# Kernel tuning notes

Measured on AMD Instinct MI355X. Metric: run time of the kernel, lower is better.

The kernel has to match this reference:

```python
"""One post-norm (DeepNorm) hybrid decoder layer with two parallel causal token mixers.

Each layer: one combined input projection of the residual stream x, whose columns are split into
  * mixer A: DSA-style sparse attention (lightweight ReLU token indexer -> top-k key selection -> gathered softmax attention)
  * mixer B: differential attention (two softmax maps per head, difference weighted by a learned lambda)
  * a Mamba-style SiLU gate path per branch, and one per-channel sigmoid merge gate per branch.
Branch outputs are gated by SiLU(z), lifted to D_MODEL by per-branch projections, merged with sigmoid gates,
sent through one output projection, then x <- LayerNorm(alpha*x + mix). A Gemma-3n style per-layer input
embedding p[i] is then projected, gated by sigmoid(W x) and added. Both mixers add a T5 learned relative
position bias (32 causal log buckets per head, one table shared by all layers).

Inputs: x (BATCH, SEQ, D_MODEL) f32, p (DEPTH, BATCH, SEQ, 256) f32, stacked per-layer weights, shared rel_bias (32, 12).
Output: (BATCH, SEQ, D_MODEL).
"""
import math
import jax, jax.numpy as jnp
from jax import lax

D_MODEL = 1024
BATCH = 1
SEQ = 16384
DEPTH = 1

A_HEADS = 8
A_HEAD_DIM = 64
A_WIDTH = A_HEADS * A_HEAD_DIM
IDX_HEADS = 8
IDX_DIM = 64
TOPK_MAX = 256
B_HEADS = 4
B_QK_DIM = 64
B_V_DIM = 2 * B_QK_DIM
B_WIDTH = B_HEADS * B_V_DIM
N_BUCKETS = 32
MAX_DISTANCE = 128
N_BIAS_HEADS = A_HEADS + B_HEADS
PLE_DIM = 256
Q_BLOCK = 128
LN_EPS = 1e-5
RMS_EPS = 1e-5
DEEPNORM_ALPHA = (2 * DEPTH) ** 0.25
DEEPNORM_BETA = (8 * DEPTH) ** -0.25

IN_SIZES = (
    A_WIDTH, A_WIDTH, A_WIDTH, A_WIDTH,
    IDX_HEADS * IDX_DIM, IDX_DIM, IDX_HEADS,
    B_HEADS * 2 * B_QK_DIM, B_HEADS * 2 * B_QK_DIM,
    B_WIDTH, B_WIDTH,
    D_MODEL, D_MODEL,
)
IN_COLS = sum(IN_SIZES)


def _split_points():
    pts, acc = [], 0
    for s in IN_SIZES[:-1]:
        acc += s
        pts.append(acc)
    return pts


def _layer_norm(x, g, b):
    xf = x.astype(jnp.float32)
    mu = jnp.mean(xf, axis=-1, keepdims=True)
    var = jnp.mean(jnp.square(xf - mu), axis=-1, keepdims=True)
    return ((xf - mu) * lax.rsqrt(var + LN_EPS) * g.astype(jnp.float32) + b.astype(jnp.float32)).astype(x.dtype)


def _rms_norm(x, g):
    xf = x.astype(jnp.float32)
    ms = jnp.mean(jnp.square(xf), axis=-1, keepdims=True)
    return (xf * lax.rsqrt(ms + RMS_EPS) * g.astype(jnp.float32)).astype(x.dtype)


def _rel_bucket(dist):
    """Causal T5 bucket of distance t - s >= 0: 16 exact buckets, 16 log-spaced up to MAX_DISTANCE."""
    n = jnp.maximum(dist, 0)
    max_exact = N_BUCKETS // 2
    nf = jnp.maximum(n, 1).astype(jnp.float32)
    large = max_exact + (jnp.log(nf / max_exact) / math.log(MAX_DISTANCE / max_exact)
                         * (N_BUCKETS - max_exact)).astype(jnp.int32)
    large = jnp.minimum(large, N_BUCKETS - 1)
    return jnp.where(n < max_exact, n, large)


def _blocks(a):
    """[B, S, ...] -> [S / Q_BLOCK, B, Q_BLOCK, ...]"""
    b, s = a.shape[:2]
    return jnp.moveaxis(a.reshape((b, s // Q_BLOCK, Q_BLOCK) + a.shape[2:]), 1, 0)


def _unblocks(a):
    """[S / Q_BLOCK, B, Q_BLOCK, ...] -> [B, S, ...]"""
    a = jnp.moveaxis(a, 0, 1)
    return a.reshape((a.shape[0], a.shape[1] * a.shape[2]) + a.shape[3:])


def _dsa_mixer(q, k, v, qi, ki, wi, bias_by_dist):
    """DSA sparse attention.
    q, k, v: [B, L, HA, DA]; qi: [B, L, HI, DI]; ki: [B, L, DI]; wi: [B, L, HI]; bias_by_dist: [L, HA].
    I[t,s] = sum_h w[t,h] * relu(q_idx[t,h] . k_idx[s]); each query keeps the top-k causal keys
    (shared by all heads) and attends over the gathered keys."""
    L = q.shape[1]
    topk = min(TOPK_MAX, L // 4)
    key_pos = jnp.arange(L)
    t0s = jnp.arange(L // Q_BLOCK) * Q_BLOCK

    def block(args):
        qb, qib, wib, t0 = args
        tq = t0 + jnp.arange(Q_BLOCK)
        dots = jnp.einsum('bqhd,bsd->bqhs', qib, ki).astype(jnp.float32) * (IDX_DIM ** -0.5)
        score = jnp.einsum('bqh,bqhs->bqs', wib.astype(jnp.float32) * (IDX_HEADS ** -0.5), jax.nn.relu(dots))
        causal = key_pos[None, :] <= tq[:, None]
        score = jnp.where(causal[None], score, -jnp.inf)
        _, idx = lax.top_k(score, topk)
        k_sel = jax.vmap(lambda kk, ii: kk[ii])(k, idx)
        v_sel = jax.vmap(lambda vv, ii: vv[ii])(v, idx)
        dist = tq[None, :, None] - idx
        valid = dist >= 0
        bias = bias_by_dist[jnp.maximum(dist, 0)]
        logits = (jnp.einsum('bqhd,bqkhd->bqhk', qb, k_sel).astype(jnp.float32) * (A_HEAD_DIM ** -0.5)
                  + jnp.swapaxes(bias, -1, -2).astype(jnp.float32))
        logits = jnp.where(valid[:, :, None, :], logits, -jnp.inf)
        probs = jax.nn.softmax(logits, axis=-1)
        return jnp.einsum('bqhk,bqkhd->bqhd', probs.astype(v.dtype), v_sel)

    out = lax.map(block, (_blocks(q), _blocks(qi), _blocks(wi), t0s))
    return _unblocks(out)


def _diff_mixer(q, k, v, lam, bias_by_dist):
    """Causal differential attention, swept over 128-query blocks.
    q, k: [B, L, HB, 2, DQ]; v: [B, L, HB, DV]; lam: scalar; bias_by_dist: [L, HB].
    out = (softmax(q1 k1^T + b) - lam * softmax(q2 k2^T + b)) v"""
    L = q.shape[1]
    key_pos = jnp.arange(L)
    t0s = jnp.arange(L // Q_BLOCK) * Q_BLOCK

    def block(args):
        qb, t0 = args
        tq = t0 + jnp.arange(Q_BLOCK)
        dist = tq[:, None] - key_pos[None, :]
        bias = jnp.moveaxis(bias_by_dist[jnp.maximum(dist, 0)], -1, 0)
        logits = (jnp.einsum('bqhmd,bshmd->bhmqs', qb, k).astype(jnp.float32) * (B_QK_DIM ** -0.5)
                  + bias[None, :, None].astype(jnp.float32))
        logits = jnp.where(dist >= 0, logits, -jnp.inf)
        probs = jax.nn.softmax(logits, axis=-1)
        attn = probs[:, :, 0] - lam * probs[:, :, 1]
        return jnp.einsum('bhqs,bshe->bqhe', attn.astype(v.dtype), v)

    out = lax.map(block, (_blocks(q), t0s))
    return _unblocks(out)


def setup_inputs(seed: int = 0) -> dict:
    key = jax.random.key(seed)
    ks = jax.random.split(key, 14)
    f32 = jnp.float32
    x = jax.random.normal(ks[0], (BATCH, SEQ, D_MODEL), f32)
    p = jax.random.normal(ks[1], (DEPTH, BATCH, SEQ, PLE_DIM), f32)
    w_in = jax.random.normal(ks[2], (DEPTH, D_MODEL, IN_COLS), f32) * D_MODEL ** -0.5
    w_pa = jax.random.normal(ks[3], (DEPTH, A_WIDTH, D_MODEL), f32) * A_WIDTH ** -0.5
    w_pb = jax.random.normal(ks[4], (DEPTH, B_WIDTH, D_MODEL), f32) * B_WIDTH ** -0.5
    w_o = jax.random.normal(ks[5], (DEPTH, D_MODEL, D_MODEL), f32) * (D_MODEL ** -0.5 * DEEPNORM_BETA)
    lambda_qk = jax.random.normal(ks[6], (DEPTH, 4, B_QK_DIM), f32) * 0.1
    subln_w = 1.0 + 0.01 * jax.random.normal(ks[7], (DEPTH, B_V_DIM), f32)
    ln_g = 1.0 + 0.01 * jax.random.normal(ks[8], (DEPTH, D_MODEL), f32)
    ln_b = 0.01 * jax.random.normal(ks[9], (DEPTH, D_MODEL), f32)
    w_ple = jax.random.normal(ks[10], (DEPTH, PLE_DIM, D_MODEL), f32) * (PLE_DIM ** -0.5 * 0.5)
    w_ple_gate = jax.random.normal(ks[11], (DEPTH, D_MODEL, D_MODEL), f32) * D_MODEL ** -0.5
    rel_bias = jax.random.normal(ks[12], (N_BUCKETS, N_BIAS_HEADS), f32) * 0.5
    return {"x": x, "p": p, "w_in": w_in, "w_pa": w_pa, "w_pb": w_pb, "w_o": w_o,
            "lambda_qk": lambda_qk, "subln_w": subln_w, "ln_g": ln_g, "ln_b": ln_b,
            "w_ple": w_ple, "w_ple_gate": w_ple_gate, "rel_bias": rel_bias}


def reference(x, p, w_in, w_pa, w_pb, w_o, lambda_qk, subln_w, ln_g, ln_b, w_ple, w_ple_gate, rel_bias):
    b, L, _ = x.shape
    split_pts = _split_points()
    bias_by_dist = rel_bias[_rel_bucket(jnp.arange(L))]
    bias_a = bias_by_dist[:, :A_HEADS]
    bias_b = bias_by_dist[:, A_HEADS:]
    for i in range(DEPTH):
        h = x @ w_in[i]
        (a_q, a_k, a_v, a_z, i_q, i_k, i_w,
         b_q, b_k, b_v, b_z, g_a, g_b) = jnp.split(h, split_pts, axis=-1)

        o_a = _dsa_mixer(a_q.reshape(b, L, A_HEADS, A_HEAD_DIM),
                         a_k.reshape(b, L, A_HEADS, A_HEAD_DIM),
                         a_v.reshape(b, L, A_HEADS, A_HEAD_DIM),
                         i_q.reshape(b, L, IDX_HEADS, IDX_DIM), i_k, i_w, bias_a)
        y_a = o_a.reshape(b, L, A_WIDTH) * jax.nn.silu(a_z)

        lam_init = 0.8 - 0.6 * math.exp(-0.3 * i)
        lq = lambda_qk[i].astype(jnp.float32)
        lam = jnp.exp(jnp.sum(lq[0] * lq[1])) - jnp.exp(jnp.sum(lq[2] * lq[3])) + lam_init
        o_b = _diff_mixer(b_q.reshape(b, L, B_HEADS, 2, B_QK_DIM),
                          b_k.reshape(b, L, B_HEADS, 2, B_QK_DIM),
                          b_v.reshape(b, L, B_HEADS, B_V_DIM), lam, bias_b)
        o_b = _rms_norm(o_b, subln_w[i]) * (1.0 - lam_init)
        y_b = o_b.reshape(b, L, B_WIDTH) * jax.nn.silu(b_z)

        merged = jax.nn.sigmoid(g_a) * (y_a @ w_pa[i]) + jax.nn.sigmoid(g_b) * (y_b @ w_pb[i])
        mix = merged @ w_o[i]

        x = _layer_norm(DEEPNORM_ALPHA * x + mix, ln_g[i], ln_b[i])
        x = x + jax.nn.sigmoid(x @ w_ple_gate[i]) * (p[i] @ w_ple[i])
    return x
```

## Files before the change

### kernel.hip

```cpp
#include <hip/hip_runtime.h>
#include <hip/hip_cooperative_groups.h>
#include <cstdint>
#include <cstdio>

typedef unsigned short bf16_t;
typedef unsigned u32x4 __attribute__((ext_vector_type(4)));
typedef unsigned u32x2 __attribute__((ext_vector_type(2)));

constexpr int L = 16384, DM = 1024, PLE = 256;
constexpr int IN_COLS = 6728;
constexpr int NTOK = 2816;
constexpr int C_AQ = 0, C_AK = 512, C_BQ = 1024, C_BK = 1536, C_IQ = 2048, C_IK = 2560, C_IW = 2624;
constexpr int WT_TOK = 0, WT_VT = 2816, WT_Z = 3840, WT_G = 4864, WT_ROWS = 6912;
constexpr float ALPHA = 1.18920711500272f;
constexpr float LAM_INIT = 0.2f;

constexpr size_t MiB = 1u << 20;
constexpr size_t WS_CTL = 0;
constexpr size_t WS_BT = 512 * 1024;
constexpr size_t WS_WIN = 1 * MiB;
constexpr size_t WS_WPA = 15 * MiB;
constexpr size_t WS_WPB = 16 * MiB;
constexpr size_t WS_WO = 17 * MiB;
constexpr size_t WS_WGT = 19 * MiB;
// ... 46 lines not shown
__host__ __device__ __forceinline__ int perm32(int rho) { const int n = rho >> 4, i = rho & 15; return 8 * (i >> 2) + 4 * n + (i & 3); }

struct Unit { int pm, pn; };
struct Gemm { const bf16_t* A; const bf16_t* Bt; int M, N, K, lda, ldb; };

struct StaticOrder {
    int nM, nN, nwg, G, c;
    __host__ __device__ void init(int M, int N, int G_, int c_) { nM = M / BM; nN = N / BM; nwg = nM * nN; G = G_; c = c_; }
    __host__ __device__ bool next(int i, Unit& u) const {
        const long L = (long)i * G + c; if (L >= nwg) return false;
        int wgid = (int)L; { const int q = nwg / NXCD, r = nwg % NXCD, xcd = wgid % NXCD, off = wgid / NXCD; wgid = (xcd < r ? xcd * (q + 1) : r * (q + 1) + (xcd - r) * q) + off; }
        const int nig = WGM * nN, gid = wgid / nig, fm = gid * WGM, gsz = (nM - fm) < WGM ? (nM - fm) : WGM;
        u.pm = fm + ((wgid % nig) % gsz); u.pn = (wgid % nig) / gsz; return true;
    }
    __device__ __forceinline__ void a_ready(const Unit&) const {}
    __device__ __forceinline__ void done(const Unit&) const {}
};


typedef float f32x2_t __attribute__((ext_vector_type(2))); typedef __bf16 bf16x2_t __attribute__((ext_vector_type(2)));
__device__ __forceinline__ unsigned cvt_pk_bf16(float lo, float hi) { f32x2_t v = {lo, hi}; bf16x2_t b = __builtin_convertvector(v, bf16x2_t); return __builtin_bit_cast(unsigned, b); }
__device__ __forceinline__ u32x4 pack8(const f32x4 a, const f32x4 b) { u32x4 w; w.x = cvt_pk_bf16(a[0], a[1]); w.y = cvt_pk_bf16(a[2], a[3]); w.z = cvt_pk_bf16(b[0], b[1]); w.w = cvt_pk_bf16(b[2], b[3]); return w; }
__device__ __forceinline__ void unpack8(const u32x4 w, f32x4& a, f32x4& b) {
    a[0] = __uint_as_float(w.x << 16); a[1] = __uint_as_float(w.x & 0xffff0000u); a[2] = __uint_as_float(w.y << 16); a[3] = __uint_as_float(w.y & 0xffff0000u);
    b[0] = __uint_as_float(w.z << 16); b[1] = __uint_as_float(w.z & 0xffff0000u); b[2] = __uint_as_float(w.w << 16); b[3] = __uint_as_float(w.w & 0xffff0000u); }
__device__ __forceinline__ float fsig(float v) { return __builtin_amdgcn_rcpf(1.f + __expf(-v)); }
__device__ __forceinline__ f32x4 sig4(const f32x4 v) { f32x4 r; r[0] = fsig(v[0]); r[1] = fsig(v[1]); r[2] = fsig(v[2]); r[3] = fsig(v[3]); return r; }
#define PG8_EPI_LOOP(...) \
    _Pragma("unroll") for (int ai = 0; ai < 2; ++ai) _Pragma("unroll") for (int m = 0; m < 4; ++m) { const size_t row = (size_t)(u.pm * BM + ai * HALF + wr * 64 + m * 16 + fr); \
    _Pragma("unroll") for (int bj = 0; bj < 2; ++bj) { const int col = u.pn * BM + bj * HALF + wc * 32 + 8 * fq; f32x4 v0 = acc[ai][bj][m][0], v1 = acc[ai][bj][m][1]; __VA_ARGS__ } }
#define PG8_EPI_SIG const f32x4 (&acc)[2][2][4][2], const Unit& u, int wr, int wc, int fr, int fq
struct EpiStoreBf { static constexpr bool PERM = true, AFTER_DRAIN = false; bf16_t* O; int ldc, pad;
    __device__ __forceinline__ void operator()(PG8_EPI_SIG) const { PG8_EPI_LOOP( *(u32x4*)(O + row * ldc + col) = pack8(v0, v1); ) } };
struct EpiVTdual { static constexpr bool PERM = true, AFTER_DRAIN = false; bf16_t* VT; bf16_t* VTOK;
    __device__ __forceinline__ void operator()(PG8_EPI_SIG) const { PG8_EPI_LOOP( const u32x4 w = pack8(v0, v1); *(u32x4*)(VT + row * 16384 + col) = w;
        if (VTOK) { VTOK[(size_t)(col + 0) * 1024 + row] = (bf16_t)(w.x & 0xffff); VTOK[(size_t)(col + 1) * 1024 + row] = (bf16_t)(w.x >> 16); VTOK[(size_t)(col + 2) * 1024 + row] = (bf16_t)(w.y & 0xffff); VTOK[(size_t)(col + 3) * 1024 + row] = (bf16_t)(w.y >> 16);
                    VTOK[(size_t)(col + 4) * 1024 + row] = (bf16_t)(w.z & 0xffff); VTOK[(size_t)(col + 5) * 1024 + row] = (bf16_t)(w.z >> 16); VTOK[(size_t)(col + 6) * 1024 + row] = (bf16_t)(w.w & 0xffff); VTOK[(size_t)(col + 7) * 1024 + row] = (bf16_t)(w.w >> 16); } ) } };
struct EpiZ { static constexpr bool PERM = true, AFTER_DRAIN = false; bf16_t* OAB;
    __device__ __forceinline__ void operator()(PG8_EPI_SIG) const { PG8_EPI_LOOP( u32x4* p = (u32x4*)(OAB + row * 1024 + col); f32x4 o0, o1; unpack8(*p, o0, o1);
        *p = pack8(v0 * sig4(v0) * o0, v1 * sig4(v1) * o1); ) } };
struct EpiG { static constexpr bool PERM = true, AFTER_DRAIN = false; bf16_t* G;
    __device__ __forceinline__ void operator()(PG8_EPI_SIG) const { PG8_EPI_LOOP( *(u32x4*)(G + row * 2048 + col) = pack8(sig4(v0), sig4(v1)); ) } };
struct EpiPA { static constexpr bool PERM = true, AFTER_DRAIN = false; const bf16_t* G; bf16_t* MRG;
    __device__ __forceinline__ void operator()(PG8_EPI_SIG) const { PG8_EPI_LOOP( f32x4 g0, g1; unpack8(*(const u32x4*)(G + row * 2048 + col), g0, g1);
        *(u32x4*)(MRG + row * 1024 + col) = pack8(g0 * v0, g1 * v1); ) } };
struct EpiPB { static constexpr bool PERM = true, AFTER_DRAIN = false; const bf16_t* G; bf16_t* MRG;
    __device__ __forceinline__ void operator()(PG8_EPI_SIG) const { PG8_EPI_LOOP( f32x4 g0, g1, m0, m1; unpack8(*(const u32x4*)(G + row * 2048 + 1024 + col), g0, g1);
        u32x4* p = (u32x4*)(MRG + row * 1024 + col); unpack8(*p, m0, m1); *p = pack8(m0 + g0 * v0, m1 + g1 * v1); ) } };
struct EpiO { static constexpr bool PERM = true, AFTER_DRAIN = false; const float* x; float* PRE;
    __device__ __forceinline__ void operator()(PG8_EPI_SIG) const { PG8_EPI_LOOP( const f32x4 x0 = *(const f32x4*)(x + row * 1024 + col), x1 = *(const f32x4*)(x + row * 1024 + col + 4);
        *(f32x4*)(PRE + row * 1024 + col) = x0 * 1.18920711500272f + v0; *(f32x4*)(PRE + row * 1024 + col + 4) = x1 * 1.18920711500272f + v1; ) } };
struct EpiGate { static constexpr bool PERM = true, AFTER_DRAIN = false; float* out; const bf16_t* PLEO;
    __device__ __forceinline__ void operator()(PG8_EPI_SIG) const { PG8_EPI_LOOP( f32x4 p0, p1; unpack8(*(const u32x4*)(PLEO + row * 1024 + col), p0, p1);
        f32x4* o = (f32x4*)(out + row * 1024 + col); const f32x4 a0 = o[0], a1 = o[1]; o[0] = a0 + sig4(v0) * p0; o[1] = a1 + sig4(v1) * p1; ) } };

template <class Epi, class Sched, bool ALIGN_EPI = false, bool SP2 = false>
__device__ __forceinline__ void gemm_phase(PG8_LAS unsigned char* lds, const Gemm g, const Sched& S, const Epi& E) {
    const int tid = threadIdx.x, wid = __builtin_amdgcn_readfirstlane(tid >> 6), lane = tid & 63, wr = wid >> 2, wc = wid & 3, fr = lane & 15, fq = lane >> 4;
    const int K = g.K, nt = K / BK;
    unsigned voffA[2], voffB[2];
#pragma unroll
    for (int i = 0; i < 2; ++i) { int R, C; stage_rc(tid * 16 + i * 8192, R, C); const int Rb = Epi::PERM ? ((R & ~31) + perm32(R & 31)) : R;
        voffA[i] = (unsigned)(R * g.lda + C) * 2u; voffB[i] = (unsigned)(Rb * g.ldb + C) * 2u; }
    const size_t kstep = (size_t)(BK * 2);
    const size_t hstepA = (size_t)HALF * g.lda * 2, hstepB = (size_t)HALF * g.ldb * 2;
    const size_t tstepA = 2 * hstepA, tstepB = 2 * hstepB;
// ... 82 lines not shown
        for (int a = 0; a < 2; ++a)
#pragma unroll
            for (int b = 0; b < 2; ++b)
#pragma unroll
                for (int m = 0; m < 4; ++m)
#pragma unroll
                    for (int n = 0; n < 2; ++n) acc[a][b][m][n] = (f32x4){0.f, 0.f, 0.f, 0.f};
        cur = nxt; cA = nA; cB = nB; ++ui;
        if constexpr (ALIGN_EPI) { if (wr == 1) PG8_BAR; }
    }
    PG8_WAIT_V(0);
    if constexpr (!ALIGN_EPI) { if (wr == 0) PG8_BAR; }
    PG8_BAR;
    if constexpr (Epi::AFTER_DRAIN) { E.fused(acc, cur, wr, wc, fr, fq, lds, wid, lane); S.done(cur); }
#undef PG8_SA
#undef PG8_SB
#undef PG8_STAGE
#undef PG8_LDA
#undef PG8_LDB
#undef PG8_MMA
#undef PG8_WAIT_V
#undef PG8_WAIT_L
#undef PG8_BAR
#undef PG8_SCHED
}
}

#define LAS __attribute__((address_space(3)))
namespace att {
typedef short bf16x8 __attribute__((ext_vector_type(8)));
typedef float f32x16 __attribute__((ext_vector_type(16)));
typedef float f32x2_t __attribute__((ext_vector_type(2))); typedef __bf16 bf16x2_t __attribute__((ext_vector_type(2)));
__device__ __forceinline__ unsigned cvtpk(float lo, float hi) { f32x2_t v = {lo, hi}; bf16x2_t b = __builtin_convertvector(v, bf16x2_t); return __builtin_bit_cast(unsigned, b); }
constexpr int KP = 144;
constexpr float LOG2E = 1.4426950408889634f, CSC = 0.125f * LOG2E, THR = 6.0f;
__device__ __forceinline__ int crow(int r, int hi) { return (r & 3) + 8 * (r >> 2) + 4 * hi; }

template <int MODE>
__device__ __forceinline__ void attn_unit(LAS unsigned char* lds, int h, int qb, const bf16_t* __restrict__ QK, const bf16_t* __restrict__ VT, const unsigned* __restrict__ BMP,
                                          const float* __restrict__ BT, const float* __restrict__ subw, float lam, bf16_t* __restrict__ OAB) {
    constexpr int DV = MODE ? 128 : 64, QB = MODE ? 128 : 256, NDT = DV / 32, NKT = MODE ? 2 : 1;
    constexpr int KBYTES = 64 * KP, VBYTES = DV * KP, KRING = NKT * KBYTES, OFF_V = 3 * KRING;
    constexpr int OFF_BIAS = OFF_V + 2 * VBYTES;
    const int tid = threadIdx.x, lane = tid & 63, wave = __builtin_amdgcn_readfirstlane(tid >> 6), ql = lane & 31, hi = lane >> 5;
    const int qw = MODE ? (wave & 3) : wave, map = MODE ? (wave >> 2) : 0;
    const int q0 = qb * QB, qw0 = q0 + 32 * qw, t = qw0 + ql;
    const int qcol = MODE ? C_BQ + (2 * h + map) * 64 : C_AQ + h * 64;
    const int kcol0 = MODE ? C_BK + (2 * h) * 64 : C_AK + h * 64;
    const int vrow0 = MODE ? 512 + h * 128 : h * 64;
    const int hb = MODE ? 8 + h : h;
    LAS float* bias2 = (LAS float*)(lds + OFF_BIAS);
    if (tid < 128) bias2[tid] = BT[tid * 12 + hb] * LOG2E;
    bf16x8 qf[4];
#pragma unroll
    for (int ks = 0; ks < 4; ++ks) qf[ks] = *(const bf16x8*)(QK + (size_t)t * NTOK + qcol + 16 * ks + 8 * hi);
    const int pr = tid >> 3, pc = tid & 7;
    u32x4 sk[NKT], sv[NKT];
    const int NT = (q0 + QB) / 64;
#define AT_GLOADK(kt) do { _Pragma("unroll") for (int i_ = 0; i_ < NKT; ++i_) sk[i_] = *(const u32x4*)(QK + (size_t)((kt) * 64 + pr) * NTOK + kcol0 + i_ * 64 + pc * 8); } while (0)
#define AT_GLOADV(kt) do { _Pragma("unroll") for (int i_ = 0; i_ < NKT; ++i_) sv[i_] = *(const u32x4*)(VT + (size_t)(vrow0 + pr + 64 * i_) * L + (kt) * 64 + pc * 8); } while (0)
#define AT_LSTOREK(buf) do { _Pragma("unroll") for (int i_ = 0; i_ < NKT; ++i_) *(LAS u32x4*)(lds + (buf) * KRING + i_ * KBYTES + pr * KP + pc * 16) = sk[i_]; } while (0)
#define AT_LSTOREV(buf) do { _Pragma("unroll") for (int i_ = 0; i_ < NKT; ++i_) *(LAS u32x4*)(lds + OFF_V + (buf) * VBYTES + (pr + 64 * i_) * KP + pc * 16) = sv[i_]; } while (0)
#define AT_QK(Sx, buf, j) do { const LAS unsigned char* kb_ = lds + (buf) * KRING + (MODE ? map * KBYTES : 0); \
        _Pragma("unroll") for (int r = 0; r < 16; ++r) Sx[r] = 0.f; \
        _Pragma("unroll") for (int ks = 0; ks < 4; ++ks) { const bf16x8 kf = *(const LAS bf16x8*)(kb_ + (32 * (j) + kperm) * KP + (16 * ks + 8 * hi) * 2); \
            Sx = __builtin_amdgcn_mfma_f32_32x32x16_bf16(kf, qf[ks], Sx, 0, 0, 0); } } while (0)
    f32x16 O[NDT];
#pragma unroll
    for (int d = 0; d < NDT; ++d)
#pragma unroll
        for (int r = 0; r < 16; ++r) O[d][r] = 0.f;
    float m_run = -INFINITY, l_run = 0.f;
    const int kperm = (ql & 0x13) | ((ql & 4) << 1) | ((ql & 8) >> 1);
    AT_GLOADK(0); AT_GLOADV(0); AT_LSTOREK(0); AT_LSTOREV(0);
    if (NT > 1) { AT_GLOADK(1); AT_LSTOREK(1); }
    __syncthreads();
    const float b31 = bias2[127];
    u32x2 mw = {0u, 0u};
    if (MODE == 0) mw = *(const u32x2*)(BMP + (size_t)t * 512);
    f32x16 S, Sn;
    AT_QK(S, 0, 0);
    int k3 = 0, kt = 0;
    const int NF = (q0 >= 176) ? (((q0 - 176) >> 6) + 1 < NT - 2 ? ((q0 - 176) >> 6) + 1 : NT - 2) : 0;
#define AT_ROWMAX(Sx, mxv) do { float a_ = __builtin_fmaxf(Sx[0], Sx[1]), b_ = __builtin_fmaxf(Sx[2], Sx[3]); \
        _Pragma("unroll") for (int r = 4; r < 16; r += 4) { a_ = __builtin_fmaxf(__builtin_fmaxf(Sx[r], Sx[r + 1]), a_); b_ = __builtin_fmaxf(__builtin_fmaxf(Sx[r + 2], Sx[r + 3]), b_); } \
        float m_ = fmaf(__builtin_fmaxf(a_, b_), CSC, b31); \
        auto rr_ = __builtin_amdgcn_permlane32_swap(__float_as_uint(m_), __float_as_uint(m_), false, false); \
        mxv = __builtin_fmaxf(__uint_as_float(rr_[0]), __uint_as_float(rr_[1])); } while (0)
#define AT_RESCALE(mxv) do { const bool need_ = mxv > m_run + THR; \
        if (__any(need_)) { const float m_new = need_ ? mxv : m_run; const float alpha = (m_new == m_run) ? 1.f : __builtin_amdgcn_exp2f(m_run - m_new); l_run *= alpha; \
            _Pragma("unroll") for (int d = 0; d < NDT; ++d) _Pragma("unroll") for (int r = 0; r < 16; ++r) O[d][r] *= alpha; \
            m_run = m_new; } } while (0)
    if (NF > 0) { float mx0; AT_ROWMAX(S, mx0); AT_RESCALE(mx0); }
    for (; kt < NF; ++kt) {
        const int cur = kt & 1, k3n = (k3 == 2) ? 0 : k3 + 1, k3nn = (k3n == 2) ? 0 : k3n + 1;
        AT_GLOADK(kt + 2); AT_GLOADV(kt + 1);
        u32x2 mwn = {0u, 0u};
        if (MODE == 0) mwn = *(const u32x2*)(BMP + (size_t)t * 512 + 2 * (kt + 1));
        const LAS unsigned char* vb = lds + OFF_V + cur * VBYTES;
#pragma unroll
        for (int j = 0; j < 2; ++j) {
            if (j == 0) AT_QK(Sn, k3, 1); else AT_QK(Sn, k3n, 0);
            const float nb = b31 - m_run;
#pragma unroll
            for (int r = 0; r < 16; ++r) S[r] = __builtin_amdgcn_exp2f(fmaf(S[r], CSC, nb));
            if (MODE == 0) { const unsigned w = (j ? mw.y : mw.x) >> (8 * hi);
#pragma unroll
                for (int r = 0; r < 16; ++r) S[r] = __uint_as_float(__float_as_uint(S[r]) & (unsigned)__builtin_amdgcn_sbfe((int)w, 16 * (r >> 3) + (r & 7), 1)); }
            float ls0 = 0.f, ls1 = 0.f;
#pragma unroll
            for (int r = 0; r < 16; r += 2) { ls0 += S[r]; ls1 += S[r + 1]; }
            l_run += ls0 + ls1;
            bf16x8 pb[2];
#pragma unroll
            for (int s2 = 0; s2 < 2; ++s2) { const int o = 8 * s2; u32x4 w;
                w.x = cvtpk(S[o + 0], S[o + 1]); w.y = cvtpk(S[o + 2], S[o + 3]); w.z = cvtpk(S[o + 4], S[o + 5]); w.w = cvtpk(S[o + 6], S[o + 7]);
                pb[s2] = __builtin_bit_cast(bf16x8, w); }
#pragma unroll
            for (int d = 0; d < NDT; ++d)
#pragma unroll
                for (int s2 = 0; s2 < 2; ++s2) {
                    const bf16x8 vf = *(const LAS bf16x8*)(vb + (32 * d + ql) * KP + (32 * j + 16 * s2 + 8 * hi) * 2);
                    O[d] = __builtin_amdgcn_mfma_f32_32x32x16_bf16(vf, pb[s2], O[d], 0, 0, 0);
                }
            float mxn; AT_ROWMAX(Sn, mxn); AT_RESCALE(mxn);
            S = Sn;
        }
        AT_LSTOREK(k3nn); AT_LSTOREV(cur ^ 1);
        k3 = k3n; mw = mwn;
        __syncthreads();
    }
    for (; kt < NT; ++kt) {
        const int cur = kt & 1, k0 = kt * 64, k3n = (k3 == 2) ? 0 : k3 + 1, k3nn = (k3n == 2) ? 0 : k3n + 1;
        const bool more1 = kt + 1 < NT, more2 = kt + 2 < NT;
        if (more2) AT_GLOADK(kt + 2);
        if (more1) AT_GLOADV(kt + 1);
        u32x2 mwn = {0u, 0u};
        if (MODE == 0 && more1) mwn = *(const u32x2*)(BMP + (size_t)t * 512 + 2 * (kt + 1));
#pragma unroll
        for (int j = 0; j < 2; ++j) {
            const int kj = k0 + 32 * j;
            if (j == 0) { if (kj + 32 <= qw0 + 31) AT_QK(Sn, k3, 1); }
            else        { if (more1 && (kj + 32 <= qw0 + 31)) AT_QK(Sn, k3n, 0); }
            if (kj <= qw0 + 31) {
                const LAS unsigned char* vb = lds + OFF_V + cur * VBYTES;
                const bool nearb = (qw0 - (kj + 31)) < 113;
                float mx = -INFINITY;
                if (nearb) {
#pragma unroll
                    for (int r = 0; r < 16; ++r) {
                        const int key = kj + 16 * (r >> 3) + 8 * hi + (r & 7); const int dist = t - key;
                        const float bb = bias2[dist < 0 ? 0 : (dist > 127 ? 127 : dist)];
                        const float e = dist < 0 ? -INFINITY : fmaf(S[r], CSC, bb);
                        S[r] = e; mx = fmaxf(mx, e);
                    }
                } else {
#pragma unroll
                    for (int r = 0; r < 16; r += 2) mx = __builtin_fmaxf(__builtin_fmaxf(S[r], S[r + 1]), mx);
                    mx = fmaf(mx, CSC, b31);
                }
                mx = fmaxf(mx, __shfl_xor(mx, 32));
                const bool need = mx > m_run + THR;
                if (__any(need)) {
                    const float m_new = need ? mx : m_run;
                    const float alpha = (m_new == m_run) ? 1.f : __builtin_amdgcn_exp2f(m_run - m_new);
                    l_run *= alpha;
#pragma unroll
                    for (int d = 0; d < NDT; ++d)
#pragma unroll
                        for (int r = 0; r < 16; ++r) O[d][r] *= alpha;
                    m_run = m_new;
                }
                if (nearb) {
#pragma unroll
                    for (int r = 0; r < 16; ++r) S[r] = __builtin_amdgcn_exp2f(S[r] - m_run);
                } else {
                    const float nb = b31 - m_run;
#pragma unroll
                    for (int r = 0; r < 16; ++r) S[r] = __builtin_amdgcn_exp2f(fmaf(S[r], CSC, nb));
                }
                if (MODE == 0) {
                    const unsigned w = (j ? mw.y : mw.x) >> (8 * hi);
#pragma unroll
                    for (int r = 0; r < 16; ++r) S[r] = __uint_as_float(__float_as_uint(S[r]) & (unsigned)__builtin_amdgcn_sbfe((int)w, 16 * (r >> 3) + (r & 7), 1));
                }
                float ls0 = 0.f, ls1 = 0.f;
#pragma unroll
                for (int r = 0; r < 16; r += 2) { ls0 += S[r]; ls1 += S[r + 1]; }
                l_run += ls0 + ls1;
                bf16x8 pb[2];
#pragma unroll
                for (int s = 0; s < 2; ++s) { const int o = 8 * s; u32x4 w;
                    w.x = cvtpk(S[o + 0], S[o + 1]); w.y = cvtpk(S[o + 2], S[o + 3]); w.z = cvtpk(S[o + 4], S[o + 5]); w.w = cvtpk(S[o + 6], S[o + 7]);
                    pb[s] = __builtin_bit_cast(bf16x8, w); }
#pragma unroll
                for (int d = 0; d < NDT; ++d)
#pragma unroll
                    for (int s = 0; s < 2; ++s) {
                        const bf16x8 vf = *(const LAS bf16x8*)(vb + (32 * d + ql) * KP + (32 * j + 16 * s + 8 * hi) * 2);
                        O[d] = __builtin_amdgcn_mfma_f32_32x32x16_bf16(vf, pb[s], O[d], 0, 0, 0);
                    }
            }
            S = Sn;
        }
        if (more2) AT_LSTOREK(k3nn);
        if (more1) AT_LSTOREV(cur ^ 1);
        k3 = k3n;
        mw = mwn;
        __syncthreads();
    }
#undef AT_GLOADK
#undef AT_ROWMAX
#undef AT_RESCALE
#undef AT_GLOADV
#undef AT_LSTOREK
#undef AT_LSTOREV
#undef AT_QK
    const float l_tot = l_run + __shfl_xor(l_run, 32);
    const float inv = 1.f / l_tot;
    if (MODE == 0) {
#pragma unroll
        for (int d = 0; d < NDT; ++d)
#pragma unroll
            for (int g = 0; g < 4; ++g) { u32x2 w; w.x = cvtpk(O[d][4 * g] * inv, O[d][4 * g + 1] * inv); w.y = cvtpk(O[d][4 * g + 2] * inv, O[d][4 * g + 3] * inv);
                *(u32x2*)(OAB + (size_t)t * 1024 + h * 64 + 32 * d + 8 * g + 4 * hi) = w; }
    } else {
        LAS float* X = (LAS float*)lds;
        if (map == 1) {
#pragma unroll
            for (int d = 0; d < NDT; ++d)
#pragma unroll
                for (int r = 0; r < 16; ++r) X[(d * 16 + r) * 256 + qw * 64 + lane] = O[d][r] * inv;
        }
        __syncthreads();
        if (map == 0) {
            float ss = 0.f;
#pragma unroll
            for (int d = 0; d < NDT; ++d)
#pragma unroll
                for (int r = 0; r < 16; ++r) { const float v = O[d][r] * inv - lam * X[(d * 16 + r) * 256 + qw * 64 + lane]; O[d][r] = v; ss += v * v; }
            ss += __shfl_xor(ss, 32);
            const float rn = rsqrtf(ss * (1.f / 128.f) + 1e-5f) * (1.f - LAM_INIT);
#pragma unroll
            for (int d = 0; d < NDT; ++d)
#pragma unroll
                for (int g = 0; g < 4; ++g) { const int e0 = 32 * d + 8 * g + 4 * hi; const float4 sw = *(const float4*)(subw + e0);
                    u32x2 w; w.x = cvtpk(O[d][4 * g] * rn * sw.x, O[d][4 * g + 1] * rn * sw.y); w.y = cvtpk(O[d][4 * g + 2] * rn * sw.z, O[d][4 * g + 3] * rn * sw.w);
                    *(u32x2*)(OAB + (size_t)t * 1024 + 512 + h * 128 + e0) = w; }
        }
        __syncthreads();
// ... 416 lines not shown
    bf16_t* QK = (bf16_t*)(ws + WS_QK); bf16_t* VT = (bf16_t*)(ws + WS_VT); bf16_t* OAB = (bf16_t*)(ws + WS_OAB);
    bf16_t* PLEO = (bf16_t*)(ws + WS_PLEO); bf16_t* Gb = (bf16_t*)(ws + WS_G); bf16_t* MRG = (bf16_t*)(ws + WS_MRG); bf16_t* XLN = (bf16_t*)(ws + WS_XLN);
    float* BT = (float*)(ws + WS_BT);
    const int lo = a.ph_lo, hi = a.ph_hi;
    volatile LAS unsigned* bst = (volatile LAS unsigned*)(lds + LDS_BYTES - 16);
    if (tid < 4) bst[tid] = 0u;
    __syncthreads();
    XcdBarrier bar = xcd_barrier_post((unsigned*)(ws + WS_CTL), bst);
#define IN(k) (lo <= (k) && (k) < hi)
#define SEAM(k) do { if (IN(k) && IN((k) + 1)) { if ((k) == PH_PRO) cooperative_groups::this_grid().sync(); else xcd_barrier(bar); } } while (0)

    if (IN(PH_PRO)) {
        LAS float* scr = (LAS float*)(lds + wave * 16384);
        const int gw = bx * NWAVES + wave, NGW = G * NWAVES;
        constexpr int I_IN = (WT_ROWS / 32) * (1024 / 64), I_PA = 32 * 8, I_O = 32 * 16, I_PLE = 32 * 4;
        constexpr int NITEMS = I_IN + 2 * I_PA + 2 * I_O + I_PLE;
        for (int it = gw; it < NITEMS; it += NGW) {
            int r = it;
            if (r < I_IN) { p0_transpose_item<1>(a.w_in, 1024, IN_COLS, WT_ROWS, WIN, scr, r, lane); continue; } r -= I_IN;
            if (r < I_PA) { p0_transpose_item<0>(a.w_pa, 512, 1024, 1024, WPA, scr, r, lane); continue; } r -= I_PA;
            if (r < I_PA) { p0_transpose_item<0>(a.w_pb, 512, 1024, 1024, WPB, scr, r, lane); continue; } r -= I_PA;
            if (r < I_O) { p0_transpose_item<0>(a.w_o, 1024, 1024, 1024, WO, scr, r, lane); continue; } r -= I_O;
            if (r < I_O) { p0_transpose_item<0>(a.w_gate, 1024, 1024, 1024, WGT, scr, r, lane); continue; } r -= I_O;
            p0_transpose_item<0>(a.w_ple, 256, 1024, 1024, WPLE, scr, r, lane);
        }
        const size_t gtid = (size_t)bx * NTHREADS + tid, gth = (size_t)G * NTHREADS;
        cvt_rows(a.x, XBF, (size_t)L * 1024 / 4, gtid, gth);
        cvt_rows(a.p, PBF, (size_t)L * 256 / 4, gtid, gth);
        if (gtid < 128 * 12) { const int n = (int)gtid / 12, h = (int)gtid % 12; BT[gtid] = a.rel_bias[rel_bucket(n) * 12 + h]; }
    }
    SEAM(PH_PRO);
    if (IN(PH_G1)) {
        { pg8::Gemm g{XBF, WIN + (size_t)WT_TOK * 1024, L, NTOK, 1024, 1024, 1024}; pg8::StaticOrder S; S.init(L, NTOK, G, bx);
          pg8::EpiStoreBf E{QK, NTOK, 0}; pg8::gemm_phase<pg8::EpiStoreBf, pg8::StaticOrder, true, true>(lds, g, S, E); }
        { pg8::Gemm g{WIN + (size_t)WT_VT * 1024, XBF, 1024, L, 1024, 1024, 1024}; pg8::StaticOrder S; S.init(1024, L, G, bx);
          pg8::EpiStoreBf E{VT, L, 0}; pg8::gemm_phase<pg8::EpiStoreBf, pg8::StaticOrder, true, true>(lds, g, S, E); }
    }
    SEAM(PH_G1);
    if (IN(PH_IDX)) {
        unsigned* BMPw = (unsigned*)(ws + WS_BMP);
        for (int p = bx; p < 512; p += G) { idx::index_unit(lds, 1023 - p, QK, BMPw); idx::index_unit(lds, p, QK, BMPw); }
    }
    if (IN(PH_ATB) || IN(PH_ATA)) {
        const int vcu = (G % 8 == 0) ? (bx % 8) * (G / 8) + bx / 8 : bx;
        const unsigned* BMP = (const unsigned*)(ws + WS_BMP);
        if (IN(PH_ATB)) {
            float la = a.lqk[lane] * a.lqk[64 + lane], lb = a.lqk[128 + lane] * a.lqk[192 + lane];
#pragma unroll
            for (int o = 1; o < 64; o <<= 1) { la += __shfl_xor(la, o); lb += __shfl_xor(lb, o); }
            const float lam = __expf(la) - __expf(lb) + LAM_INIT;
            for (int p = vcu; p < 256; p += G) { const int h = p >> 6, xq = p & 63;
                att::attn_unit<1>(lds, h, 127 - xq, QK, VT, BMP, BT, a.subw, lam, OAB);
                att::attn_unit<1>(lds, h, xq, QK, VT, BMP, BT, a.subw, lam, OAB); }
        }
        SEAM(PH_ATB);
        if (IN(PH_ATA)) {
            for (int p = vcu; p < 256; p += G) { const int h = p >> 5, xq = p & 31;
                att::attn_unit<0>(lds, h, 63 - xq, QK, VT, BMP, BT, a.subw, 0.f, OAB);
                att::attn_unit<0>(lds, h, xq, QK, VT, BMP, BT, a.subw, 0.f, OAB); }
        }
    }
    SEAM(PH_ATA);
    if (IN(PH_T1)) {
        { pg8::Gemm g{XBF, WIN + (size_t)WT_Z * 1024, L, 1024, 1024, 1024, 1024}; pg8::StaticOrder S; S.init(L, 1024, G, bx);
          pg8::EpiZ E{OAB}; pg8::gemm_phase<pg8::EpiZ, pg8::StaticOrder, true, true>(lds, g, S, E); }
        { pg8::Gemm g{XBF, WIN + (size_t)WT_G * 1024, L, 2048, 1024, 1024, 1024}; pg8::StaticOrder S; S.init(L, 2048, G, bx);
          pg8::EpiG E{Gb}; pg8::gemm_phase<pg8::EpiG, pg8::StaticOrder, true, true>(lds, g, S, E); }
// ... 51 lines not shown
```

Before: 1.869 ms.

## Pipeline attention with direct global-to-LDS loads, swizzled LDS and pre-scaled queries

The attention kernel now loads K/V tiles with global_load_lds straight into a triple-buffered, XOR-swizzled LDS layout with no padding, replacing the register round-trip and padded rows. The projection GEMM epilogue pre-scales the Q columns by the softmax scale times log2e, which removes the per-element fma in the exponent. The far-field loop is software-pipelined: the PV MFMA for the previous block runs alongside the next QK^T MFMA, QK starts from a running-max offset (cinit), and K fragments are prefetched. This is meant to cut VGPR staging, LDS bank conflicts and exp latency stalls, but it adds LDS footprint and brings bf16 rounding of scaled Q and complex rescale bookkeeping.

```diff
diff --git a/kernel.hip b/kernel.hip
--- a/kernel.hip
+++ b/kernel.hip
@@ -102,6 +102,9 @@
 #define PG8_EPI_SIG const f32x4 (&acc)[2][2][4][2], const Unit& u, int wr, int wc, int fr, int fq
 struct EpiStoreBf { static constexpr bool PERM = true, AFTER_DRAIN = false; bf16_t* O; int ldc, pad;
     __device__ __forceinline__ void operator()(PG8_EPI_SIG) const { PG8_EPI_LOOP( *(u32x4*)(O + row * ldc + col) = pack8(v0, v1); ) } };
+struct EpiTok { static constexpr bool PERM = true, AFTER_DRAIN = false; bf16_t* O; int ldc, pad;
+    __device__ __forceinline__ void operator()(PG8_EPI_SIG) const { PG8_EPI_LOOP( const float sc = (col < 512 || (col >= 1024 && col < 1536)) ? 0.18033688011112042f : 1.f;
+        *(u32x4*)(O + row * ldc + col) = pack8(v0 * sc, v1 * sc); ) } };
 struct EpiVTdual { static constexpr bool PERM = true, AFTER_DRAIN = false; bf16_t* VT; bf16_t* VTOK;
     __device__ __forceinline__ void operator()(PG8_EPI_SIG) const { PG8_EPI_LOOP( const u32x4 w = pack8(v0, v1); *(u32x4*)(VT + row * 16384 + col) = w;
         if (VTOK) { VTOK[(size_t)(col + 0) * 1024 + row] = (bf16_t)(w.x & 0xffff); VTOK[(size_t)(col + 1) * 1024 + row] = (bf16_t)(w.x >> 16); VTOK[(size_t)(col + 2) * 1024 + row] = (bf16_t)(w.y & 0xffff); VTOK[(size_t)(col + 3) * 1024 + row] = (bf16_t)(w.y >> 16);
@@ -250,7 +253,7 @@
 typedef float f32x16 __attribute__((ext_vector_type(16)));
 typedef float f32x2_t __attribute__((ext_vector_type(2))); typedef __bf16 bf16x2_t __attribute__((ext_vector_type(2)));
 __device__ __forceinline__ unsigned cvtpk(float lo, float hi) { f32x2_t v = {lo, hi}; bf16x2_t b = __builtin_convertvector(v, bf16x2_t); return __builtin_bit_cast(unsigned, b); }
-constexpr int KP = 144;
+constexpr int KP = 128;
 constexpr float LOG2E = 1.4426950408889634f, CSC = 0.125f * LOG2E, THR = 6.0f;
 __device__ __forceinline__ int crow(int r, int hi) { return (r & 3) + 8 * (r >> 2) + 4 * hi; }
 
@@ -259,7 +262,7 @@
                                           const float* __restrict__ BT, const float* __restrict__ subw, float lam, bf16_t* __restrict__ OAB) {
     constexpr int DV = MODE ? 128 : 64, QB = MODE ? 128 : 256, NDT = DV / 32, NKT = MODE ? 2 : 1;
     constexpr int KBYTES = 64 * KP, VBYTES = DV * KP, KRING = NKT * KBYTES, OFF_V = 3 * KRING;
-    constexpr int OFF_BIAS = OFF_V + 2 * VBYTES;
+    constexpr int OFF_BIAS = OFF_V + 3 * VBYTES;
     const int tid = threadIdx.x, lane = tid & 63, wave = __builtin_amdgcn_readfirstlane(tid >> 6), ql = lane & 31, hi = lane >> 5;
     const int qw = MODE ? (wave & 3) : wave, map = MODE ? (wave >> 2) : 0;
     const int q0 = qb * QB, qw0 = q0 + 32 * qw, t = qw0 + ql;
@@ -272,16 +275,19 @@
     bf16x8 qf[4];
 #pragma unroll
     for (int ks = 0; ks < 4; ++ks) qf[ks] = *(const bf16x8*)(QK + (size_t)t * NTOK + qcol + 16 * ks + 8 * hi);
-    const int pr = tid >> 3, pc = tid & 7;
-    u32x4 sk[NKT], sv[NKT];
+    const int pr = tid >> 3, pc = tid & 7, pcs = pc ^ ((pr >> 1) & 7);
     const int NT = (q0 + QB) / 64;
-#define AT_GLOADK(kt) do { _Pragma("unroll") for (int i_ = 0; i_ < NKT; ++i_) sk[i_] = *(const u32x4*)(QK + (size_t)((kt) * 64 + pr) * NTOK + kcol0 + i_ * 64 + pc * 8); } while (0)
-#define AT_GLOADV(kt) do { _Pragma("unroll") for (int i_ = 0; i_ < NKT; ++i_) sv[i_] = *(const u32x4*)(VT + (size_t)(vrow0 + pr + 64 * i_) * L + (kt) * 64 + pc * 8); } while (0)
-#define AT_LSTOREK(buf) do { _Pragma("unroll") for (int i_ = 0; i_ < NKT; ++i_) *(LAS u32x4*)(lds + (buf) * KRING + i_ * KBYTES + pr * KP + pc * 16) = sk[i_]; } while (0)
-#define AT_LSTOREV(buf) do { _Pragma("unroll") for (int i_ = 0; i_ < NKT; ++i_) *(LAS u32x4*)(lds + OFF_V + (buf) * VBYTES + (pr + 64 * i_) * KP + pc * 16) = sv[i_]; } while (0)
+#define AT_DMAK(kt, slot) do { _Pragma("unroll") for (int i_ = 0; i_ < NKT; ++i_) \
+        __builtin_amdgcn_global_load_lds((const unsigned*)(QK + (size_t)((kt) * 64 + pr) * NTOK + kcol0 + i_ * 64 + pcs * 8), (LAS unsigned*)(lds + (slot) * KRING + i_ * KBYTES + wave * 1024), 16, 0, 0); } while (0)
+#define AT_DMAV(kt, buf) do { _Pragma("unroll") for (int i_ = 0; i_ < NKT; ++i_) \
+        __builtin_amdgcn_global_load_lds((const unsigned*)(VT + (size_t)(vrow0 + pr + 64 * i_) * L + (kt) * 64 + pcs * 8), (LAS unsigned*)(lds + OFF_V + (buf) * VBYTES + i_ * 8192 + wave * 1024), 16, 0, 0); } while (0)
 #define AT_QK(Sx, buf, j) do { const LAS unsigned char* kb_ = lds + (buf) * KRING + (MODE ? map * KBYTES : 0); \
         _Pragma("unroll") for (int r = 0; r < 16; ++r) Sx[r] = 0.f; \
-        _Pragma("unroll") for (int ks = 0; ks < 4; ++ks) { const bf16x8 kf = *(const LAS bf16x8*)(kb_ + (32 * (j) + kperm) * KP + (16 * ks + 8 * hi) * 2); \
+        _Pragma("unroll") for (int ks = 0; ks < 4; ++ks) { const bf16x8 kf = *(const LAS bf16x8*)(kb_ + (32 * (j) + kperm) * KP + (((2 * ks) ^ kx) << 4)); \
+            Sx = __builtin_amdgcn_mfma_f32_32x32x16_bf16(kf, qf[ks], Sx, 0, 0, 0); } } while (0)
+#define AT_QKC(Sx, buf, j) do { const LAS unsigned char* kb_ = lds + (buf) * KRING + (MODE ? map * KBYTES : 0); \
+        { const bf16x8 kf = *(const LAS bf16x8*)(kb_ + (32 * (j) + kperm) * KP + (kx << 4)); Sx = __builtin_amdgcn_mfma_f32_32x32x16_bf16(kf, qf[0], cinit, 0, 0, 0); } \
+        _Pragma("unroll") for (int ks = 1; ks < 4; ++ks) { const bf16x8 kf = *(const LAS bf16x8*)(kb_ + (32 * (j) + kperm) * KP + (((2 * ks) ^ kx) << 4)); \
             Sx = __builtin_amdgcn_mfma_f32_32x32x16_bf16(kf, qf[ks], Sx, 0, 0, 0); } } while (0)
     f32x16 O[NDT];
 #pragma unroll
@@ -290,8 +296,10 @@
         for (int r = 0; r < 16; ++r) O[d][r] = 0.f;
     float m_run = -INFINITY, l_run = 0.f;
     const int kperm = (ql & 0x13) | ((ql & 4) << 1) | ((ql & 8) >> 1);
-    AT_GLOADK(0); AT_GLOADV(0); AT_LSTOREK(0); AT_LSTOREV(0);
-    if (NT > 1) { AT_GLOADK(1); AT_LSTOREK(1); }
+    const int kx = hi ^ ((kperm >> 1) & 7), vx = hi ^ ((ql >> 1) & 7);
+    __syncthreads();
+    AT_DMAK(0, 0); AT_DMAV(0, 0);
+    if (NT > 1) AT_DMAK(1, 1);
     __syncthreads();
     const float b31 = bias2[127];
     u32x2 mw = {0u, 0u};
@@ -302,57 +310,115 @@
     const int NF = (q0 >= 176) ? (((q0 - 176) >> 6) + 1 < NT - 2 ? ((q0 - 176) >> 6) + 1 : NT - 2) : 0;
 #define AT_ROWMAX(Sx, mxv) do { float a_ = __builtin_fmaxf(Sx[0], Sx[1]), b_ = __builtin_fmaxf(Sx[2], Sx[3]); \
         _Pragma("unroll") for (int r = 4; r < 16; r += 4) { a_ = __builtin_fmaxf(__builtin_fmaxf(Sx[r], Sx[r + 1]), a_); b_ = __builtin_fmaxf(__builtin_fmaxf(Sx[r + 2], Sx[r + 3]), b_); } \
-        float m_ = fmaf(__builtin_fmaxf(a_, b_), CSC, b31); \
+        float m_ = __builtin_fmaxf(a_, b_); \
         auto rr_ = __builtin_amdgcn_permlane32_swap(__float_as_uint(m_), __float_as_uint(m_), false, false); \
         mxv = __builtin_fmaxf(__uint_as_float(rr_[0]), __uint_as_float(rr_[1])); } while (0)
-#define AT_RESCALE(mxv) do { const bool need_ = mxv > m_run + THR; \
-        if (__any(need_)) { const float m_new = need_ ? mxv : m_run; const float alpha = (m_new == m_run) ? 1.f : __builtin_amdgcn_exp2f(m_run - m_new); l_run *= alpha; \
+#define AT_RESCALE(Sx, mxv) do { const bool need_ = mxv > THR; \
+        if (__any(need_)) { const float dl_ = need_ ? mxv : 0.f; const float alpha = __builtin_amdgcn_exp2f(-dl_); l_run *= alpha; m_run += dl_; \
             _Pragma("unroll") for (int d = 0; d < NDT; ++d) _Pragma("unroll") for (int r = 0; r < 16; ++r) O[d][r] *= alpha; \
-            m_run = m_new; } } while (0)
-    if (NF > 0) { float mx0; AT_ROWMAX(S, mx0); AT_RESCALE(mx0); }
+            _Pragma("unroll") for (int r = 0; r < 16; ++r) { Sx[r] -= dl_; cinit[r] -= dl_; } } } while (0)
+    f32x16 cinit;
+    if (NF > 0) {
+        float mx0; AT_ROWMAX(S, mx0); m_run = mx0 + b31;
+#pragma unroll
+        for (int r = 0; r < 16; ++r) { S[r] -= mx0; cinit[r] = -mx0; }
+    }
+    bf16x8 pbP[2];
+    { const u32x4 z = {0u, 0u, 0u, 0u}; pbP[0] = __builtin_bit_cast(bf16x8, z); pbP[1] = pbP[0]; }
+    int k3p = 2;
+    bf16x8 kfN[4];
+    if (MODE == 0) { const LAS unsigned char* kb_ = lds + k3 * KRING + (MODE ? map * KBYTES : 0);
+#pragma unroll
+      for (int ks = 0; ks < 4; ++ks) kfN[ks] = *(const LAS bf16x8*)(kb_ + (32 + kperm) * KP + (((2 * ks) ^ kx) << 4)); }
     for (; kt < NF; ++kt) {
-        const int cur = kt & 1, k3n = (k3 == 2) ? 0 : k3 + 1, k3nn = (k3n == 2) ? 0 : k3n + 1;
-        AT_GLOADK(kt + 2); AT_GLOADV(kt + 1);
+        const int k3n = (k3 == 2) ? 0 : k3 + 1, k3nn = (k3n == 2) ? 0 : k3n + 1;
+        AT_DMAK(kt + 2, k3nn); AT_DMAV(kt + 1, k3n);
         u32x2 mwn = {0u, 0u};
         if (MODE == 0) mwn = *(const u32x2*)(BMP + (size_t)t * 512 + 2 * (kt + 1));
-        const LAS unsigned char* vb = lds + OFF_V + cur * VBYTES;
 #pragma unroll
         for (int j = 0; j < 2; ++j) {
-            if (j == 0) AT_QK(Sn, k3, 1); else AT_QK(Sn, k3n, 0);
-            const float nb = b31 - m_run;
-#pragma unroll
-            for (int r = 0; r < 16; ++r) S[r] = __builtin_amdgcn_exp2f(fmaf(S[r], CSC, nb));
+            const LAS unsigned char* vbp = lds + OFF_V + ((j == 1 || kt == 0) ? k3 : k3p) * VBYTES;
+            const int jp = (j == 1) ? 0 : ((kt == 0) ? 0 : 1);
+            constexpr int NH = MODE ? 0 : 2;
+            bf16x8 vfA[2][2];
+#pragma unroll
+            for (int d = 0; d < NH; ++d)
+#pragma unroll
+                for (int s2 = 0; s2 < 2; ++s2) vfA[d][s2] = *(const LAS bf16x8*)(vbp + (32 * d + ql) * KP + (((4 * jp + 2 * s2) ^ vx) << 4));
+            if (NH) __builtin_amdgcn_sched_barrier(0);
+            if (MODE == 0) { Sn = __builtin_amdgcn_mfma_f32_32x32x16_bf16(kfN[0], qf[0], cinit, 0, 0, 0);
+#pragma unroll
+                for (int ks = 1; ks < 4; ++ks) Sn = __builtin_amdgcn_mfma_f32_32x32x16_bf16(kfN[ks], qf[ks], Sn, 0, 0, 0); }
+            else { if (j == 0) AT_QKC(Sn, k3, 1); else AT_QKC(Sn, k3n, 0); }
+#pragma unroll
+            for (int d = 0; d < NH; ++d)
+#pragma unroll
+                for (int s2 = 0; s2 < 2; ++s2) O[d] = __builtin_amdgcn_mfma_f32_32x32x16_bf16(vfA[d][s2], pbP[s2], O[d], 0, 0, 0);
+#pragma unroll
+            for (int d = NH; d < NDT; ++d)
+#pragma unroll
+                for (int s2 = 0; s2 < 2; ++s2) {
+                    const bf16x8 vf = *(const LAS bf16x8*)(vbp + (32 * d + ql) * KP + (((4 * jp + 2 * s2) ^ vx) << 4));
+                    O[d] = __builtin_amdgcn_mfma_f32_32x32x16_bf16(vf, pbP[s2], O[d], 0, 0, 0);
+                }
+            if (MODE == 0) {
+                const LAS unsigned char* kb_ = lds + k3n * KRING + (MODE ? map * KBYTES : 0);
+#pragma unroll
+                for (int ks = 0; ks < 4; ++ks) kfN[ks] = *(const LAS bf16x8*)(kb_ + (32 * (j == 0 ? 0 : 1) + kperm) * KP + (((2 * ks) ^ kx) << 4)); }
+#pragma unroll
+            for (int r = 0; r < 16; ++r) S[r] = __builtin_amdgcn_exp2f(S[r]);
             if (MODE == 0) { const unsigned w = (j ? mw.y : mw.x) >> (8 * hi);
 #pragma unroll
-                for (int r = 0; r < 16; ++r) S[r] = __uint_as_float(__float_as_uint(S[r]) & (unsigned)__builtin_amdgcn_sbfe((int)w, 16 * (r >> 3) + (r & 7), 1)); }
+                for (int r = 0; r < 16; ++r) { int m_ = __builtin_amdgcn_sbfe((int)w, 16 * (r >> 3) + (r & 7), 1); asm volatile("" : "+v"(m_));
+                    S[r] = __uint_as_float(__float_as_uint(S[r]) & (unsigned)m_); } }
             float ls0 = 0.f, ls1 = 0.f;
 #pragma unroll
             for (int r = 0; r < 16; r += 2) { ls0 += S[r]; ls1 += S[r + 1]; }
             l_run += ls0 + ls1;
-            bf16x8 pb[2];
-#pragma unroll
-            for (int s2 = 0; s2 < 2; ++s2) { const int o = 8 * s2; u32x4 w;
-                w.x = cvtpk(S[o + 0], S[o + 1]); w.y = cvtpk(S[o + 2], S[o + 3]); w.z = cvtpk(S[o + 4], S[o + 5]); w.w = cvtpk(S[o + 6], S[o + 7]);
-                pb[s2] = __builtin_bit_cast(bf16x8, w); }
-#pragma unroll
-            for (int d = 0; d < NDT; ++d)
-#pragma unroll
-                for (int s2 = 0; s2 < 2; ++s2) {
-                    const bf16x8 vf = *(const LAS bf16x8*)(vb + (32 * d + ql) * KP + (32 * j + 16 * s2 + 8 * hi) * 2);
-                    O[d] = __builtin_amdgcn_mfma_f32_32x32x16_bf16(vf, pb[s2], O[d], 0, 0, 0);
-                }
-            float mxn; AT_ROWMAX(Sn, mxn); AT_RESCALE(mxn);
+            u32x4 pw[2];
+#pragma unroll
+            for (int s2 = 0; s2 < 2; ++s2) { const int o = 8 * s2;
+                pw[s2].x = cvtpk(S[o + 0], S[o + 1]); pw[s2].y = cvtpk(S[o + 2], S[o + 3]); pw[s2].z = cvtpk(S[o + 4], S[o + 5]); pw[s2].w = cvtpk(S[o + 6], S[o + 7]); }
+            float mxn; AT_ROWMAX(Sn, mxn);
+            { const bool need_ = mxn > THR;
+              if (__any(need_)) { const float dl_ = need_ ? mxn : 0.f; const float alpha = __builtin_amdgcn_exp2f(-dl_); l_run *= alpha; m_run += dl_;
+#pragma unroll
+                  for (int d = 0; d < NDT; ++d)
+#pragma unroll
+                      for (int r = 0; r < 16; ++r) O[d][r] *= alpha;
+#pragma unroll
+                  for (int r = 0; r < 16; ++r) { Sn[r] -= dl_; cinit[r] -= dl_; }
+#pragma unroll
+                  for (int s2 = 0; s2 < 2; ++s2) {
+                      pw[s2].x = cvtpk(__uint_as_float(pw[s2].x << 16) * alpha, __uint_as_float(pw[s2].x & 0xffff0000u) * alpha);
+                      pw[s2].y = cvtpk(__uint_as_float(pw[s2].y << 16) * alpha, __uint_as_float(pw[s2].y & 0xffff0000u) * alpha);
+                      pw[s2].z = cvtpk(__uint_as_float(pw[s2].z << 16) * alpha, __uint_as_float(pw[s2].z & 0xffff0000u) * alpha);
+                      pw[s2].w = cvtpk(__uint_as_float(pw[s2].w << 16) * alpha, __uint_as_float(pw[s2].w & 0xffff0000u) * alpha); } } }
+            pbP[0] = __builtin_bit_cast(bf16x8, pw[0]); pbP[1] = __builtin_bit_cast(bf16x8, pw[1]);
             S = Sn;
         }
-        AT_LSTOREK(k3nn); AT_LSTOREV(cur ^ 1);
-        k3 = k3n; mw = mwn;
+        k3p = k3; k3 = k3n; mw = mwn;
         __syncthreads();
+    }
+    if (NF > 0) {
+        const LAS unsigned char* vbp = lds + OFF_V + k3p * VBYTES;
+#pragma unroll
+        for (int d = 0; d < NDT; ++d)
+#pragma unroll
+            for (int s2 = 0; s2 < 2; ++s2) {
+                const bf16x8 vf = *(const LAS bf16x8*)(vbp + (32 * d + ql) * KP + (((4 + 2 * s2) ^ vx) << 4));
+                O[d] = __builtin_amdgcn_mfma_f32_32x32x16_bf16(vf, pbP[s2], O[d], 0, 0, 0);
+            }
+    }
+    if (NF > 0) {
+#pragma unroll
+        for (int r = 0; r < 16; ++r) S[r] -= cinit[r];
     }
     for (; kt < NT; ++kt) {
         const int cur = kt & 1, k0 = kt * 64, k3n = (k3 == 2) ? 0 : k3 + 1, k3nn = (k3n == 2) ? 0 : k3n + 1;
         const bool more1 = kt + 1 < NT, more2 = kt + 2 < NT;
-        if (more2) AT_GLOADK(kt + 2);
-        if (more1) AT_GLOADV(kt + 1);
+        if (more2) AT_DMAK(kt + 2, k3nn);
+        if (more1) AT_DMAV(kt + 1, k3n);
         u32x2 mwn = {0u, 0u};
         if (MODE == 0 && more1) mwn = *(const u32x2*)(BMP + (size_t)t * 512 + 2 * (kt + 1));
 #pragma unroll
@@ -361,7 +427,7 @@
             if (j == 0) { if (kj + 32 <= qw0 + 31) AT_QK(Sn, k3, 1); }
             else        { if (more1 && (kj + 32 <= qw0 + 31)) AT_QK(Sn, k3n, 0); }
             if (kj <= qw0 + 31) {
-                const LAS unsigned char* vb = lds + OFF_V + cur * VBYTES;
+                const LAS unsigned char* vb = lds + OFF_V + k3 * VBYTES;
                 const bool nearb = (qw0 - (kj + 31)) < 113;
                 float mx = -INFINITY;
                 if (nearb) {
@@ -369,13 +435,13 @@
                     for (int r = 0; r < 16; ++r) {
                         const int key = kj + 16 * (r >> 3) + 8 * hi + (r & 7); const int dist = t - key;
                         const float bb = bias2[dist < 0 ? 0 : (dist > 127 ? 127 : dist)];
-                        const float e = dist < 0 ? -INFINITY : fmaf(S[r], CSC, bb);
+                        const float e = dist < 0 ? -INFINITY : S[r] + bb;
                         S[r] = e; mx = fmaxf(mx, e);
                     }
                 } else {
 #pragma unroll
                     for (int r = 0; r < 16; r += 2) mx = __builtin_fmaxf(__builtin_fmaxf(S[r], S[r + 1]), mx);
-                    mx = fmaf(mx, CSC, b31);
+                    mx = mx + b31;
                 }
                 mx = fmaxf(mx, __shfl_xor(mx, 32));
                 const bool need = mx > m_run + THR;
@@ -395,7 +461,7 @@
                 } else {
                     const float nb = b31 - m_run;
 #pragma unroll
-                    for (int r = 0; r < 16; ++r) S[r] = __builtin_amdgcn_exp2f(fmaf(S[r], CSC, nb));
+                    for (int r = 0; r < 16; ++r) S[r] = __builtin_amdgcn_exp2f(S[r] + nb);
                 }
                 if (MODE == 0) {
                     const unsigned w = (j ? mw.y : mw.x) >> (8 * hi);
@@ -415,25 +481,22 @@
                 for (int d = 0; d < NDT; ++d)
 #pragma unroll
                     for (int s = 0; s < 2; ++s) {
-                        const bf16x8 vf = *(const LAS bf16x8*)(vb + (32 * d + ql) * KP + (32 * j + 16 * s + 8 * hi) * 2);
+                        const bf16x8 vf = *(const LAS bf16x8*)(vb + (32 * d + ql) * KP + (((4 * j + 2 * s) ^ vx) << 4));
                         O[d] = __builtin_amdgcn_mfma_f32_32x32x16_bf16(vf, pb[s], O[d], 0, 0, 0);
                     }
             }
             S = Sn;
         }
-        if (more2) AT_LSTOREK(k3nn);
-        if (more1) AT_LSTOREV(cur ^ 1);
         k3 = k3n;
         mw = mwn;
         __syncthreads();
     }
-#undef AT_GLOADK
+#undef AT_DMAK
 #undef AT_ROWMAX
 #undef AT_RESCALE
-#undef AT_GLOADV
-#undef AT_LSTOREK
-#undef AT_LSTOREV
+#undef AT_DMAV
 #undef AT_QK
+#undef AT_QKC
     const float l_tot = l_run + __shfl_xor(l_run, 32);
     const float inv = 1.f / l_tot;
     if (MODE == 0) {
@@ -916,7 +979,7 @@
     SEAM(PH_PRO);
     if (IN(PH_G1)) {
         { pg8::Gemm g{XBF, WIN + (size_t)WT_TOK * 1024, L, NTOK, 1024, 1024, 1024}; pg8::StaticOrder S; S.init(L, NTOK, G, bx);
-          pg8::EpiStoreBf E{QK, NTOK, 0}; pg8::gemm_phase<pg8::EpiStoreBf, pg8::StaticOrder, true, true>(lds, g, S, E); }
+          pg8::EpiTok E{QK, NTOK, 0}; pg8::gemm_phase<pg8::EpiTok, pg8::StaticOrder, true, true>(lds, g, S, E); }
         { pg8::Gemm g{WIN + (size_t)WT_VT * 1024, XBF, 1024, L, 1024, 1024, 1024}; pg8::StaticOrder S; S.init(1024, L, G, bx);
           pg8::EpiStoreBf E{VT, L, 0}; pg8::gemm_phase<pg8::EpiStoreBf, pg8::StaticOrder, true, true>(lds, g, S, E); }
     }
```

After: 1.725 ms. -7.7%, faster.
